# Performance work log

Measured on AMD Instinct MI355X. Metric: run time of the kernel, lower is better.

## Reference

```python
"""Hybrid streaming-encoder residual layer (chunk-causal, CHUNK = 64 frames).

Per layer (post-norm with DeepNorm residual scaling, alpha = (2*DEPTH)^(1/4)):
  1. x <- LN(alpha*x + 0.5*SwiGLU_1(x))                     macaron half-step FFN
  2. one combined projection of x -> [gMLP u | gMLP v | q | k | v | gate_a | gate_b]
     branch A: chunked gMLP spatial gating unit, 8 channel groups of 128, 128x128
               position-mixing matrix per group, block-lower-triangular at chunk granularity
     branch B: differential attention, 8 heads, ALiBi distance penalty, block-causal chunk mask
     each branch projected to D_MODEL, merged with per-channel sigmoid gates, one output projection
     x <- LN(alpha*x + W_o(sig(g_a)*A + sig(g_b)*B))
  3. x <- LN(alpha*x + 0.5*SwiGLU_2(x))                     macaron half-step FFN
  4. x <- LN(alpha*x + sigmoid(x W_g) * (p[i] W_p))         gated per-layer embedding

Inputs: x (BATCH, SEQ, D_MODEL), p (DEPTH, BATCH, SEQ, 256), per-layer parameters stacked over DEPTH.
Output: (BATCH, SEQ, D_MODEL).
"""
import math
import jax, jax.numpy as jnp
from jax import lax
import numpy as np

D_MODEL = 2048
BATCH = 4
SEQ = 4096
DEPTH = 1

CHUNK = 64
D_FF = 5632
P_DIM = 256
SGU_BLOCK = 128
SGU_GROUPS = 8
SGU_GROUP_DIM = 128
SGU_WIDTH = SGU_GROUPS * SGU_GROUP_DIM
N_HEADS = 8
HEAD_DIM = 64
V_HEAD_DIM = 2 * HEAD_DIM
QK_WIDTH = N_HEADS * 2 * HEAD_DIM
ATTN_WIDTH = N_HEADS * V_HEAD_DIM
Q_BLOCK = 128
IN_COLS = 2 * SGU_WIDTH + 2 * QK_WIDTH + ATTN_WIDTH + 2 * D_MODEL
ALPHA = (2 * DEPTH) ** 0.25
BETA = (8 * DEPTH) ** -0.25
LN_EPS = 1e-5


def layer_norm(x, g, b):
    xf = x.astype(jnp.float32)
    mu = jnp.mean(xf, axis=-1, keepdims=True)
    var = jnp.mean(jnp.square(xf - mu), axis=-1, keepdims=True)
    y = (xf - mu) * lax.rsqrt(var + LN_EPS)
    return (y * g.astype(jnp.float32) + b.astype(jnp.float32)).astype(x.dtype)


def swiglu(x, w_gu, w_down):
    gate, up = jnp.split(x @ w_gu, 2, axis=-1)
    return (jax.nn.silu(gate) * up) @ w_down


def gmlp_sgu(u, v, ln_g, ln_b, w_s, b_s):
    """u, v: (B, S, SGU_WIDTH). out = u * (W_s v_norm + b) per 128-position block and channel group."""
    B, S, _ = u.shape
    v = layer_norm(v, ln_g, ln_b)
    pos = jnp.arange(SGU_BLOCK)
    allowed = (pos[None, :] // CHUNK) <= (pos[:, None] // CHUNK)
    w = jnp.where(allowed[None], w_s, jnp.zeros_like(w_s))
    vb = v.reshape(B, S // SGU_BLOCK, SGU_BLOCK, SGU_GROUPS, SGU_GROUP_DIM)
    s = jnp.einsum('gts,bnsgc->bntgc', w, vb) + b_s.T[None, None, :, :, None]
    return u * s.reshape(B, S, SGU_WIDTH)


def diff_attention(q, k, v, lam, slopes):
    """q, k: (B, S, H, 2, HEAD_DIM); v: (B, S, H, V_HEAD_DIM) -> (B, S, H, V_HEAD_DIM).
    A = softmax(q1 k1^T/sqrt(d) - ALiBi) - lam * softmax(q2 k2^T/sqrt(d) - ALiBi), block-causal over chunks."""
    B, S, H = q.shape[0], q.shape[1], q.shape[2]
    nq = S // Q_BLOCK
    scale = HEAD_DIM ** -0.5
    qb = q.reshape(B, nq, Q_BLOCK, H, 2, HEAD_DIM).transpose(1, 0, 2, 3, 4, 5)
    kpos = jnp.arange(S)

    def block(args):
        qi, qblk = args
        tpos = qi * Q_BLOCK + jnp.arange(Q_BLOCK)
        s = jnp.einsum('bqhmd,bkhmd->bhmqk', qblk, k).astype(jnp.float32) * scale
        dist = jnp.abs(tpos[:, None] - kpos[None, :]).astype(jnp.float32)
        allowed = (kpos[None, :] // CHUNK) <= (tpos[:, None] // CHUNK)
        s = s - slopes[None, :, None, None, None] * dist
        s = jnp.where(allowed, s, -jnp.inf)
        probs = jax.nn.softmax(s, axis=-1)
        a = probs[:, :, 0] - lam * probs[:, :, 1]
        return jnp.einsum('bhqk,bkhe->bqhe', a.astype(v.dtype), v)

    out = lax.map(block, (jnp.arange(nq), qb))
    return out.transpose(1, 0, 2, 3, 4).reshape(B, S, H, V_HEAD_DIM)


def head_rms_norm(o, g):
    of = o.astype(jnp.float32)
    y = of * lax.rsqrt(jnp.mean(jnp.square(of), axis=-1, keepdims=True) + LN_EPS)
    return (y * g.reshape(N_HEADS, V_HEAD_DIM).astype(jnp.float32)).astype(o.dtype)


def setup_inputs(seed: int = 0) -> dict:
    key = jax.random.key(seed)
    ks = iter(jax.random.split(key, 40))
    f32 = jnp.float32
    L = DEPTH

    def nrm(shape, scale):
        return jax.random.normal(next(ks), shape, f32) * scale

    def gain(shape):
        return 1.0 + nrm(shape, 0.05)

    def bias(shape):
        return nrm(shape, 0.02)

    return {
        "x": nrm((BATCH, SEQ, D_MODEL), 1.0),
        "p": nrm((DEPTH, BATCH, SEQ, P_DIM), 1.0),
        "ffn1_w_gu": nrm((L, D_MODEL, 2 * D_FF), D_MODEL ** -0.5),
        "ffn1_w_down": nrm((L, D_FF, D_MODEL), BETA * D_FF ** -0.5),
        "ln1_g": gain((L, D_MODEL)),
        "ln1_b": bias((L, D_MODEL)),
        "w_in": nrm((L, D_MODEL, IN_COLS), D_MODEL ** -0.5),
        "sgu_ln_g": gain((L, SGU_WIDTH)),
        "sgu_ln_b": bias((L, SGU_WIDTH)),
        "sgu_w": nrm((L, SGU_GROUPS, SGU_BLOCK, SGU_BLOCK), SGU_BLOCK ** -0.5),
        "sgu_b": 1.0 + nrm((L, SGU_GROUPS, SGU_BLOCK), 0.1),
        "lam_q1": nrm((L, HEAD_DIM), 0.1),
        "lam_k1": nrm((L, HEAD_DIM), 0.1),
        "lam_q2": nrm((L, HEAD_DIM), 0.1),
        "lam_k2": nrm((L, HEAD_DIM), 0.1),
        "attn_norm_g": gain((L, ATTN_WIDTH)),
        "w_branch_a": nrm((L, SGU_WIDTH, D_MODEL), SGU_WIDTH ** -0.5),
        "w_branch_b": nrm((L, ATTN_WIDTH, D_MODEL), ATTN_WIDTH ** -0.5),
        "w_out": nrm((L, D_MODEL, D_MODEL), BETA * D_MODEL ** -0.5),
        "ln2_g": gain((L, D_MODEL)),
        "ln2_b": bias((L, D_MODEL)),
        "ffn2_w_gu": nrm((L, D_MODEL, 2 * D_FF), D_MODEL ** -0.5),
        "ffn2_w_down": nrm((L, D_FF, D_MODEL), BETA * D_FF ** -0.5),
        "ln3_g": gain((L, D_MODEL)),
        "ln3_b": bias((L, D_MODEL)),
        "w_pe_gate": nrm((L, D_MODEL, D_MODEL), D_MODEL ** -0.5),
        "w_pe_proj": nrm((L, P_DIM, D_MODEL), BETA * P_DIM ** -0.5),
        "ln4_g": gain((L, D_MODEL)),
        "ln4_b": bias((L, D_MODEL)),
    }


def reference(x, p, ffn1_w_gu, ffn1_w_down, ln1_g, ln1_b, w_in, sgu_ln_g, sgu_ln_b,
              sgu_w, sgu_b, lam_q1, lam_k1, lam_q2, lam_k2, attn_norm_g, w_branch_a,
              w_branch_b, w_out, ln2_g, ln2_b, ffn2_w_gu, ffn2_w_down, ln3_g, ln3_b,
              w_pe_gate, w_pe_proj, ln4_g, ln4_b):
    B, S, _ = x.shape
    slopes = jnp.asarray(2.0 ** (-8.0 * np.arange(1, N_HEADS + 1) / N_HEADS), dtype=jnp.float32)
    splits = np.cumsum([SGU_WIDTH, SGU_WIDTH, QK_WIDTH, QK_WIDTH, ATTN_WIDTH, D_MODEL]).tolist()
    for i in range(DEPTH):
        lam_init = 0.8 - 0.6 * math.exp(-0.3 * i)
        x = layer_norm(ALPHA * x + 0.5 * swiglu(x, ffn1_w_gu[i], ffn1_w_down[i]), ln1_g[i], ln1_b[i])
        proj = x @ w_in[i]
        u, v, q, k, val, g_a, g_b = jnp.split(proj, splits, axis=-1)
        y_a = gmlp_sgu(jax.nn.gelu(u), jax.nn.gelu(v), sgu_ln_g[i], sgu_ln_b[i], sgu_w[i], sgu_b[i])
        lam = (jnp.exp(jnp.sum(lam_q1[i].astype(jnp.float32) * lam_k1[i].astype(jnp.float32)))
               - jnp.exp(jnp.sum(lam_q2[i].astype(jnp.float32) * lam_k2[i].astype(jnp.float32)))
               + lam_init)
        o = diff_attention(q.reshape(B, S, N_HEADS, 2, HEAD_DIM),
                           k.reshape(B, S, N_HEADS, 2, HEAD_DIM),
                           val.reshape(B, S, N_HEADS, V_HEAD_DIM), lam, slopes)
        y_b = (head_rms_norm(o, attn_norm_g[i]) * (1.0 - lam_init)).reshape(B, S, ATTN_WIDTH)
        merged = jax.nn.sigmoid(g_a) * (y_a @ w_branch_a[i]) + jax.nn.sigmoid(g_b) * (y_b @ w_branch_b[i])
        x = layer_norm(ALPHA * x + merged @ w_out[i], ln2_g[i], ln2_b[i])
        x = layer_norm(ALPHA * x + 0.5 * swiglu(x, ffn2_w_gu[i], ffn2_w_down[i]), ln3_g[i], ln3_b[i])
        e = jax.nn.sigmoid(x @ w_pe_gate[i]) * (p[i] @ w_pe_proj[i])
        x = layer_norm(ALPHA * x + e, ln4_g[i], ln4_b[i])
    return x
```

## Files before the change

### kernel.hip

```cpp
#include <hip/hip_runtime.h>
#include <hip/hip_cooperative_groups.h>
#include <cstdio>
#include <cstdint>
namespace cg = cooperative_groups;

#define LAS __attribute__((address_space(3)))
typedef unsigned short bf16_t;
typedef short bf16x8 __attribute__((ext_vector_type(8)));
typedef float f32x2 __attribute__((ext_vector_type(2)));
typedef float f32x4 __attribute__((ext_vector_type(4)));
typedef float f32x16 __attribute__((ext_vector_type(16)));
typedef unsigned u32x2 __attribute__((ext_vector_type(2)));
typedef unsigned u32x4 __attribute__((ext_vector_type(4)));
typedef __bf16 bf16x2_t __attribute__((ext_vector_type(2)));

constexpr int DM = 2048, SEQ = 4096, NB = 4, MROWS = NB * SEQ, DFF = 5632, PDIM = 256;
constexpr int PCOLS = 8192;
constexpr int PC_U = 0, PC_V = 1024, PC_Q = 2048, PC_K = 3072, PC_GA = 4096, PC_GB = 6144;
constexpr float LN_EPS = 1e-5f;
constexpr float ALPHA = 1.189207115002721f;
constexpr float QSCALE = 0.125f * 1.4426950408889634f;

constexpr size_t MiB = 1u << 20;
constexpr size_t WS_WGU = 1 * MiB;
constexpr size_t WS_WD = 45 * MiB;
constexpr size_t WS_WIN = 67 * MiB;
constexpr size_t WS_WA = 103 * MiB;
constexpr size_t WS_WB = 107 * MiB;
constexpr size_t WS_WOUT = 111 * MiB;
constexpr size_t WS_WG = 119 * MiB;
constexpr size_t WS_WP = 127 * MiB;
constexpr size_t WS_XB = 128 * MiB;
constexpr size_t WS_PB = 192 * MiB;
constexpr size_t WS_BIG = 200 * MiB;
constexpr size_t WS_PE = 376 * MiB;
constexpr size_t WS_VT = 456 * MiB;
constexpr size_t WS_END = 488 * MiB;

constexpr int LDS_BYTES = 147456;

__device__ __forceinline__ unsigned cvtpk(float lo, float hi) { f32x2 v = {lo, hi}; bf16x2_t b = __builtin_convertvector(v, bf16x2_t); return __builtin_bit_cast(unsigned, b); }
__device__ __forceinline__ float bflo(unsigned w) { return __uint_as_float(w << 16); }
__device__ __forceinline__ float bfhi(unsigned w) { return __uint_as_float(w & 0xffff0000u); }
__device__ __forceinline__ float sigm(float x) { return __builtin_amdgcn_rcpf(1.f + __builtin_amdgcn_exp2f(-1.4426950408889634f * x)); }
__device__ __forceinline__ float gelu_t(float x) { return x * sigm(1.5957691216057308f * (x + 0.044715f * x * x * x)); }
__device__ __forceinline__ float wave_sum(float v) {
#pragma unroll
    for (int o = 1; o < 64; o <<= 1) v += __shfl_xor(v, o);
    return v;
}
#define MFMA32(a, b, c) __builtin_amdgcn_mfma_f32_32x32x16_bf16((a), (b), (c), 0, 0, 0)

namespace pg8 {
constexpr int BM = 256, BK = 64, HALF = 128, HTB = HALF * BK * 2, STAGE_BYTES = 8 * HTB, NXCD = 8, WGM = 8;
__host__ __device__ __forceinline__ int lds_byte(int r, int c) { const int st = (r >> 4) * 2 + (c >> 5), rr = r & 15, cc = c & 31, ob = rr * 64 + cc * 2; return st * 1024 + (ob ^ (((ob >> 9) & 1) << 5)); }
__host__ __device__ __forceinline__ void stage_rc(int b, int& R, int& C) { const int st = b / 1024, sb = b % 1024, swz = sb ^ (((sb >> 9) & 1) << 5); R = (st >> 1) * 16 + swz / 64; C = (st & 1) * 32 + (swz % 64) / 2; }
__host__ __device__ __forceinline__ int perm32(int rho) { const int n = rho >> 4, i = rho & 15; return 8 * (i >> 2) + 4 * n + (i & 3); }

struct Unit { int pm, pn; };
struct Gemm { const bf16_t* A; const bf16_t* Bt; int M, N, K, lda, ldb; };

struct StaticOrder {
    int nM, nN, nwg, G, c;
    __device__ void init(int M, int N, int G_, int c_) { nM = M / BM; nN = N / BM; nwg = nM * nN; G = G_; c = c_; }
    __device__ bool next(int i, Unit& u) const {
        const long L = (long)i * G + c; if (L >= nwg) return false;
        int wgid = (int)L; { const int q = nwg / NXCD, r = nwg % NXCD, xcd = wgid % NXCD, off = wgid / NXCD; wgid = (xcd < r ? xcd * (q + 1) : r * (q + 1) + (xcd - r) * q) + off; }
        const int nig = WGM * nN, gid = wgid / nig, fm = gid * WGM, gsz = (nM - fm) < WGM ? (nM - fm) : WGM;
        u.pm = fm + ((wgid % nig) % gsz); u.pn = (wgid % nig) / gsz; return true;
    }
};

typedef f32x4 Acc[2][2][4][2];

struct EpiBf16 {
    static constexpr bool PERM = true;
    bf16_t* O; int ldc;
    __device__ __forceinline__ void operator()(const Acc& acc, const Unit& u, int wr, int wc, int fr, int fq) const {
        const int row0 = u.pm * BM + wr * 64 + fr, col0 = u.pn * BM + wc * 32 + 8 * fq;
#pragma unroll
        for (int ai = 0; ai < 2; ++ai)
#pragma unroll
            for (int m = 0; m < 4; ++m) { bf16_t* rowp = O + (size_t)(row0 + ai * HALF + m * 16) * ldc + col0;
#pragma unroll
                for (int bj = 0; bj < 2; ++bj) { const f32x4 v0 = acc[ai][bj][m][0], v1 = acc[ai][bj][m][1];
                    u32x4 w; w.x = cvtpk(v0[0], v0[1]); w.y = cvtpk(v0[2], v0[3]); w.z = cvtpk(v1[0], v1[1]); w.w = cvtpk(v1[2], v1[3]);
                    *(u32x4*)(rowp + bj * HALF) = w; } }
    }
};
struct EpiSwiGLU {
    static constexpr bool PERM = true;
    bf16_t* O; int ldc;
    __device__ __forceinline__ void operator()(const Acc& acc, const Unit& u, int wr, int wc, int fr, int fq) const {
        const int row0 = u.pm * BM + wr * 64 + fr, col0 = u.pn * HALF + wc * 32 + 8 * fq;
#pragma unroll
        for (int ai = 0; ai < 2; ++ai)
#pragma unroll
            for (int m = 0; m < 4; ++m) { bf16_t* rowp = O + (size_t)(row0 + ai * HALF + m * 16) * ldc + col0;
                float h[8];
#pragma unroll
                for (int n = 0; n < 2; ++n)
#pragma unroll
                    for (int j = 0; j < 4; ++j) { const float g = acc[ai][0][m][n][j], up = acc[ai][1][m][n][j]; h[n * 4 + j] = g * sigm(g) * up; }
                u32x4 w; w.x = cvtpk(h[0], h[1]); w.y = cvtpk(h[2], h[3]); w.z = cvtpk(h[4], h[5]); w.w = cvtpk(h[6], h[7]);
                *(u32x4*)rowp = w; }
    }
};
struct EpiProj {
    static constexpr bool PERM = true;
    bf16_t* O; int ldc;
    __device__ __forceinline__ void operator()(const Acc& acc, const Unit& u, int wr, int wc, int fr, int fq) const {
        const int row0 = u.pm * BM + wr * 64 + fr, col0 = u.pn * BM + wc * 32 + 8 * fq;
        const int mode = u.pn < 8 ? 0 : (u.pn < 12 ? 1 : (u.pn < 16 ? 2 : 3));
#pragma unroll
        for (int ai = 0; ai < 2; ++ai)
#pragma unroll
            for (int m = 0; m < 4; ++m) { bf16_t* rowp = O + (size_t)(row0 + ai * HALF + m * 16) * ldc + col0;
#pragma unroll
                for (int bj = 0; bj < 2; ++bj) { float h[8];
#pragma unroll
                    for (int n = 0; n < 2; ++n)
#pragma unroll
                        for (int j = 0; j < 4; ++j) { const float x = acc[ai][bj][m][n][j];
                            h[n * 4 + j] = mode == 0 ? gelu_t(x) : (mode == 1 ? x * QSCALE : (mode == 2 ? x : sigm(x))); }
                    u32x4 w; w.x = cvtpk(h[0], h[1]); w.y = cvtpk(h[2], h[3]); w.z = cvtpk(h[4], h[5]); w.w = cvtpk(h[6], h[7]);
                    *(u32x4*)(rowp + bj * HALF) = w; } }
    }
};
struct EpiGate {
    static constexpr bool PERM = true;
    const bf16_t* G; const bf16_t* T; bf16_t* O; int ld;
    __device__ __forceinline__ void operator()(const Acc& acc, const Unit& u, int wr, int wc, int fr, int fq) const {
        const int row0 = u.pm * BM + wr * 64 + fr, col0 = u.pn * BM + wc * 32 + 8 * fq;
#pragma unroll
        for (int ai = 0; ai < 2; ++ai)
#pragma unroll
            for (int m = 0; m < 4; ++m) { const size_t off = (size_t)(row0 + ai * HALF + m * 16) * ld + col0;
#pragma unroll
                for (int bj = 0; bj < 2; ++bj) { const u32x4 gw = *(const u32x4*)(G + off + bj * HALF);
                    u32x4 tw = (u32x4){0u, 0u, 0u, 0u}; if (T) tw = *(const u32x4*)(T + off + bj * HALF);
                    const f32x4 v0 = acc[ai][bj][m][0], v1 = acc[ai][bj][m][1];
                    u32x4 w;
                    w.x = cvtpk(bflo(tw.x) + bflo(gw.x) * v0[0], bfhi(tw.x) + bfhi(gw.x) * v0[1]);
                    w.y = cvtpk(bflo(tw.y) + bflo(gw.y) * v0[2], bfhi(tw.y) + bfhi(gw.y) * v0[3]);
                    w.z = cvtpk(bflo(tw.z) + bflo(gw.z) * v1[0], bfhi(tw.z) + bfhi(gw.z) * v1[1]);
                    w.w = cvtpk(bflo(tw.w) + bflo(gw.w) * v1[2], bfhi(tw.w) + bfhi(gw.w) * v1[3]);
                    *(u32x4*)(O + off + bj * HALF) = w; }
                asm volatile("" ::: "memory"); }
    }
};
template <int MODE> struct EpiRes {
    static constexpr bool PERM = false;
    const float* base; float* out; const bf16_t* PE; int ldc; float a, s;
    __device__ __forceinline__ void operator()(const Acc& acc, const Unit& u, int wr, int wc, int fr, int fq) const {
        const int row0 = u.pm * BM + wr * 64 + fr, col0 = u.pn * BM + wc * 32 + 4 * fq;
#pragma unroll
        for (int ai = 0; ai < 2; ++ai)
#pragma unroll
            for (int m = 0; m < 4; ++m) { const size_t off = (size_t)(row0 + ai * HALF + m * 16) * ldc + col0;
#pragma unroll
                for (int bj = 0; bj < 2; ++bj)
#pragma unroll
                    for (int n = 0; n < 2; ++n) { const size_t o2 = off + bj * HALF + n * 16; const f32x4 bs = *(const f32x4*)(base + o2); f32x4 v = acc[ai][bj][m][n];
                        if (MODE == 1) { const u32x2 pw = *(const u32x2*)(PE + o2);
                            v = (f32x4){sigm(v[0]) * bflo(pw.x), sigm(v[1]) * bfhi(pw.x), sigm(v[2]) * bflo(pw.y), sigm(v[3]) * bfhi(pw.y)}; }
                        *(f32x4*)(out + o2) = bs * a + v * s; }
                asm volatile("" ::: "memory"); }
    }
};

template <class Epi>
__device__ __forceinline__ void gemm_phase(LAS unsigned char* lds, const Gemm g, const StaticOrder& S, const Epi& E) {
    const int tid = threadIdx.x, wid = __builtin_amdgcn_readfirstlane(tid >> 6), lane = tid & 63, wr = wid >> 2, wc = wid & 3, fr = lane & 15, fq = lane >> 4;
    const int K = g.K, nt = K / BK;
    unsigned voffA[2], voffB[2];
#pragma unroll
    for (int i = 0; i < 2; ++i) { int R, C; stage_rc(tid * 16 + i * 8192, R, C); const int Rb = Epi::PERM ? ((R & ~31) + perm32(R & 31)) : R;
        voffA[i] = (unsigned)(R * g.lda + C) * 2u; voffB[i] = (unsigned)(Rb * g.ldb + C) * 2u; }
    const size_t kstep = (size_t)(BK * 2);
    const size_t hA = (size_t)HALF * g.lda * 2, hB = (size_t)HALF * g.ldb * 2;
    const size_t tA = 2 * hA, tB = 2 * hB;
    const unsigned ldsw = (unsigned)wid * 1024u;
    const int aoff = lds_byte(wr * 64 + fr, fq * 8), boff = lds_byte(wc * 32 + fr, fq * 8);
#define PG8_SA(b, h) (((b) * 2 + (h)) * HTB)
#define PG8_SB(b, h) ((4 + (b) * 2 + (h)) * HTB)
#define PG8_STAGE(bufoff, gbase, voff) do { _Pragma("unroll") for (int _i = 0; _i < 2; ++_i) \
        __builtin_amdgcn_global_load_lds((const unsigned*)((const char*)(gbase) + (voff)[_i]), (LAS unsigned*)(lds + (bufoff) + ldsw + _i * 8192), 16, 0, 0); } while (0)
#define PG8_LDA(dst, b, h) do { _Pragma("unroll") for (int m = 0; m < 4; ++m) _Pragma("unroll") for (int k = 0; k < 2; ++k) dst[m][k] = *(const LAS bf16x8*)(lds + PG8_SA(b, h) + aoff + m * 2048 + k * 1024); } while (0)
#define PG8_LDB(dst, b, h) do { _Pragma("unroll") for (int n = 0; n < 2; ++n) _Pragma("unroll") for (int k = 0; k < 2; ++k) dst[n][k] = *(const LAS bf16x8*)(lds + PG8_SB(b, h) + boff + n * 2048 + k * 1024); } while (0)
#define PG8_MMA(ai, bj, At, Bt) do { __builtin_amdgcn_s_setprio(1); _Pragma("unroll") for (int m = 0; m < 4; ++m) _Pragma("unroll") for (int n = 0; n < 2; ++n) _Pragma("unroll") for (int k = 0; k < 2; ++k) \
        acc[ai][bj][m][n] = __builtin_amdgcn_mfma_f32_16x16x32_bf16(Bt[n][k], At[m][k], acc[ai][bj][m][n], 0, 0, 0); __builtin_amdgcn_s_setprio(0); } while (0)
#define PG8_WAIT_V(n) asm volatile("s_waitcnt vmcnt(" #n ")" ::: "memory")
#define PG8_WAIT_L(n) asm volatile("s_waitcnt lgkmcnt(" #n ")" ::: "memory")
#define PG8_BAR __builtin_amdgcn_s_barrier()
#define PG8_SCHED __builtin_amdgcn_sched_barrier(0)
    Unit cur, nxt; int ui = 0;
    if (!S.next(0, cur)) return;
    Acc acc;
#pragma unroll
    for (int a = 0; a < 2; ++a)
#pragma unroll
        for (int b = 0; b < 2; ++b)
#pragma unroll
            for (int m = 0; m < 4; ++m)
#pragma unroll
                for (int n = 0; n < 2; ++n) acc[a][b][m][n] = (f32x4){0.f, 0.f, 0.f, 0.f};
    bf16x8 At[4][2], B0[2][2], B1[2][2];
    const char* cA = (const char*)g.A + (size_t)cur.pm * tA; const char* cB = (const char*)g.Bt + (size_t)cur.pn * tB;
    PG8_STAGE(PG8_SB(0, 0), cB, voffB); PG8_STAGE(PG8_SB(0, 1), cB + hB, voffB); PG8_STAGE(PG8_SA(0, 0), cA, voffA); PG8_STAGE(PG8_SA(0, 1), cA + hA, voffA);
    if (wr == 1) PG8_BAR;
    PG8_WAIT_V(2); PG8_BAR;
    PG8_STAGE(PG8_SB(1, 0), cB + kstep, voffB); PG8_STAGE(PG8_SA(1, 0), cA + kstep, voffA); PG8_STAGE(PG8_SB(1, 1), cB + hB + kstep, voffB);
    PG8_WAIT_V(6); PG8_BAR;
    for (;;) {
        const bool has_next = S.next(ui + 1, nxt);
        const char* nA = has_next ? (const char*)g.A + (size_t)nxt.pm * tA : cA; const char* nB = has_next ? (const char*)g.Bt + (size_t)nxt.pn * tB : cB;
        for (int t = 0; t < nt; t += 2) {
            const bool last = (t == nt - 2);
            const char* a1 = cA + (size_t)(t + 1) * kstep;
            const char* a2 = last ? nA : cA + (size_t)(t + 2) * kstep; const char* b2 = last ? nB : cB + (size_t)(t + 2) * kstep;
            const char* a3 = a2 + kstep; const char* b3 = b2 + kstep;
            PG8_LDB(B0, 0, 0); PG8_LDB(B1, 0, 1); PG8_SCHED; PG8_LDA(At, 0, 0); PG8_STAGE(PG8_SA(1, 1), a1 + hA, voffA);
            PG8_WAIT_V(8); PG8_WAIT_L(0); PG8_BAR; PG8_MMA(0, 0, At, B0); PG8_MMA(0, 1, At, B1); PG8_BAR; PG8_SCHED;
            PG8_LDA(At, 0, 1); PG8_STAGE(PG8_SB(0, 0), b2, voffB); PG8_STAGE(PG8_SB(0, 1), b2 + hB, voffB); PG8_STAGE(PG8_SA(0, 0), a2, voffA);
            PG8_WAIT_V(8); PG8_WAIT_L(0); PG8_BAR; PG8_MMA(1, 0, At, B0); PG8_MMA(1, 1, At, B1); PG8_BAR; PG8_SCHED;
            PG8_LDB(B0, 1, 0); PG8_LDB(B1, 1, 1); PG8_SCHED; PG8_LDA(At, 1, 0); PG8_STAGE(PG8_SA(0, 1), a2 + hA, voffA);
            PG8_WAIT_V(8); PG8_WAIT_L(0); PG8_BAR; PG8_MMA(0, 0, At, B0); PG8_MMA(0, 1, At, B1); PG8_BAR; PG8_SCHED;
            PG8_LDA(At, 1, 1); PG8_STAGE(PG8_SB(1, 0), b3, voffB); PG8_STAGE(PG8_SB(1, 1), b3 + hB, voffB); PG8_STAGE(PG8_SA(1, 0), a3, voffA);
            PG8_WAIT_V(8); PG8_WAIT_L(0); PG8_BAR; PG8_MMA(1, 0, At, B0); PG8_MMA(1, 1, At, B1); PG8_BAR; PG8_SCHED;
        }
        if (wr == 0) PG8_BAR;
        E(acc, cur, wr, wc, fr, fq);
        if (!has_next) break;
#pragma unroll
        for (int a = 0; a < 2; ++a)
#pragma unroll
            for (int b = 0; b < 2; ++b)
#pragma unroll
                for (int m = 0; m < 4; ++m)
#pragma unroll
                    for (int n = 0; n < 2; ++n) acc[a][b][m][n] = (f32x4){0.f, 0.f, 0.f, 0.f};
        cur = nxt; cA = nA; cB = nB; ++ui;
        if (wr == 1) PG8_BAR;
    }
    PG8_WAIT_V(0);
    PG8_BAR;
#undef PG8_SA
#undef PG8_SB
#undef PG8_STAGE
#undef PG8_LDA
#undef PG8_LDB
#undef PG8_MMA
#undef PG8_WAIT_V
#undef PG8_WAIT_L
#undef PG8_BAR
#undef PG8_SCHED
}
}

template <class Map>
__device__ __forceinline__ void transpose_w(const float* __restrict__ W, int K, int N, bf16_t* WT, Map map, LAS float* scr, int gw, int NGW, int lane) {
    const int nblk = N / 64, nitems = (K / 64) * nblk;
    for (int it = gw; it < nitems; it += NGW) {
        const int kb = it / nblk, nb = it % nblk, k0 = kb * 64, n0 = nb * 64;
        const int l16 = lane & 15, l4 = lane >> 4;
#pragma unroll 4
        for (int i = 0; i < 16; ++i) { const int kk = 4 * i + l4; const f32x4 v = *(const f32x4*)(W + (size_t)(k0 + kk) * N + n0 + 4 * l16);
            LAS float* d = scr + kk * 65 + 4 * l16; d[0] = v[0]; d[1] = v[1]; d[2] = v[2]; d[3] = v[3]; }
        asm volatile("s_waitcnt lgkmcnt(0)" ::: "memory");
        const int c = lane & 7; const int drow0 = map(n0);
#pragma unroll
        for (int j = 0; j < 8; ++j) { const int n = (lane >> 3) + 8 * j; const LAS float* s = scr + (8 * c) * 65 + n;
            u32x4 o; o.x = cvtpk(s[0], s[65]); o.y = cvtpk(s[2 * 65], s[3 * 65]); o.z = cvtpk(s[4 * 65], s[5 * 65]); o.w = cvtpk(s[6 * 65], s[7 * 65]);
            *(u32x4*)(WT + (size_t)(drow0 + n) * K + k0 + 8 * c) = o; }
        asm volatile("s_waitcnt lgkmcnt(0)" ::: "memory");
    }
}
struct MapId { __device__ __forceinline__ int operator()(int n0) const { return n0; } };
struct MapGU { __device__ __forceinline__ int operator()(int n0) const { const int bj = n0 / DFF, j = n0 % DFF; return (j / 128) * 256 + bj * 128 + (j % 128); } };
struct MapIn { __device__ __forceinline__ int operator()(int n0) const { return n0 < 4096 ? n0 : (n0 < 5120 ? n0 + 4096 : n0 - 1024); } };

__device__ __forceinline__ void cvt_flat(const float* __restrict__ src, bf16_t* dst, size_t n, int gt, int NGT) {
    for (size_t i = (size_t)gt * 8; i < n; i += (size_t)NGT * 8) { const f32x4 a = *(const f32x4*)(src + i), b = *(const f32x4*)(src + i + 4);
        u32x4 w; w.x = cvtpk(a[0], a[1]); w.y = cvtpk(a[2], a[3]); w.z = cvtpk(b[0], b[1]); w.w = cvtpk(b[2], b[3]); *(u32x4*)(dst + i) = w; }
}

template <bool WB> __device__ __forceinline__ void ln_row(float* row, const float* __restrict__ g, const float* __restrict__ b, bf16_t* xb, int lane) {
    f32x4* xr = (f32x4*)row + lane;
    f32x4 v[8]; float s = 0.f;
#pragma unroll
    for (int j = 0; j < 8; ++j) { v[j] = xr[64 * j]; s += (v[j][0] + v[j][1]) + (v[j][2] + v[j][3]); }
    const float mean = wave_sum(s) * (1.f / DM); float s2 = 0.f;
#pragma unroll
    for (int j = 0; j < 8; ++j) { v[j] = v[j] - mean; s2 += (v[j][0] * v[j][0] + v[j][1] * v[j][1]) + (v[j][2] * v[j][2] + v[j][3] * v[j][3]); }
    const float rstd = 1.f / sqrtf(wave_sum(s2) * (1.f / DM) + LN_EPS);
    u32x2* o8 = (u32x2*)xb + lane;
#pragma unroll
    for (int j = 0; j < 8; ++j) { const f32x4 gg = ((const f32x4*)g)[lane + 64 * j], bb = ((const f32x4*)b)[lane + 64 * j]; const f32x4 o = v[j] * rstd * gg + bb;
        xr[64 * j] = o; if (WB) { u32x2 w; w.x = cvtpk(o[0], o[1]); w.y = cvtpk(o[2], o[3]); o8[64 * j] = w; } }
}

namespace att {
constexpr int KPB = 272, VPB = 144;
constexpr int KBUF = 64 * KPB, VBUF = 128 * VPB, BUFB = KBUF + VBUF;

template <bool DIAG>
__device__ __forceinline__ void tile_step(const LAS unsigned char* kb, const LAS unsigned char* vb, const bf16x8 (&qf)[4], f32x16 (&O)[4], float& m_run, float& l_run,
                                          float sl2, int kv0, int qrow, int m, int r32, int hi) {
    f32x16 S0, S1;
    if (DIAG) { S0 = (f32x16){}; S1 = (f32x16){}; }
    else {
        const float b8 = sl2 * (float)(8 * hi);
#pragma unroll
        for (int r = 0; r < 16; ++r) { S0[r] = fmaf(sl2, (float)(16 * (r >> 3) + (r & 7)), b8); S1[r] = S0[r]; }
    }
    const int prow = (r32 & 19) | ((r32 & 4) << 1) | ((r32 & 8) >> 1);
    const LAS unsigned char* kp = kb + prow * KPB + (m * 64 + 8 * hi) * 2;
#pragma unroll
    for (int d0 = 0; d0 < 4; ++d0) { const bf16x8 k0 = *(const LAS bf16x8*)(kp + d0 * 32), k1 = *(const LAS bf16x8*)(kp + 32 * KPB + d0 * 32);
        S0 = MFMA32(k0, qf[d0], S0); S1 = MFMA32(k1, qf[d0], S1); }
    float ref0, ref1, mx, off;
    if (DIAG) {
        const float kbase = (float)(kv0 + 8 * hi - qrow);
#pragma unroll
        for (int r = 0; r < 16; ++r) { const float cr = (float)(16 * (r >> 3) + (r & 7)); S0[r] = fmaf(-fabsf(kbase + cr), sl2, S0[r]); S1[r] = fmaf(-fabsf(kbase + 32.f + cr), sl2, S1[r]); }
        mx = fmaxf(S0[0], S1[0]);
#pragma unroll
        for (int r = 1; r < 16; ++r) mx = fmaxf(mx, fmaxf(S0[r], S1[r]));
        off = sl2 * (float)qrow;
    } else {
        float m0 = S0[0], m1 = S1[0];
#pragma unroll
        for (int r = 1; r < 16; ++r) { m0 = fmaxf(m0, S0[r]); m1 = fmaxf(m1, S1[r]); }
        mx = fmaxf(m0, m1 + 32.f * sl2);
        off = sl2 * (float)kv0;
    }
    mx = fmaxf(mx, __shfl_xor(mx, 32));
    const float m_new = fmaxf(m_run, mx + off);
    ref0 = m_new - off; ref1 = DIAG ? ref0 : ref0 - 32.f * sl2;
    const float alpha = __builtin_amdgcn_exp2f(m_run - m_new); m_run = m_new;
    float ps = 0.f;
#pragma unroll
    for (int r = 0; r < 16; ++r) { S0[r] = __builtin_amdgcn_exp2f(S0[r] - ref0); S1[r] = __builtin_amdgcn_exp2f(S1[r] - ref1); ps += S0[r] + S1[r]; }
    l_run = l_run * alpha + ps;
    if (__any(alpha != 1.0f)) {
#pragma unroll
        for (int d = 0; d < 4; ++d)
#pragma unroll
            for (int r = 0; r < 16; ++r) O[d][r] *= alpha;
    }
    bf16x8 pf[4];
    { u32x4 p;
      p.x = cvtpk(S0[0], S0[1]); p.y = cvtpk(S0[2], S0[3]); p.z = cvtpk(S0[4], S0[5]); p.w = cvtpk(S0[6], S0[7]); pf[0] = __builtin_bit_cast(bf16x8, p);
      p.x = cvtpk(S0[8], S0[9]); p.y = cvtpk(S0[10], S0[11]); p.z = cvtpk(S0[12], S0[13]); p.w = cvtpk(S0[14], S0[15]); pf[1] = __builtin_bit_cast(bf16x8, p);
      p.x = cvtpk(S1[0], S1[1]); p.y = cvtpk(S1[2], S1[3]); p.z = cvtpk(S1[4], S1[5]); p.w = cvtpk(S1[6], S1[7]); pf[2] = __builtin_bit_cast(bf16x8, p);
      p.x = cvtpk(S1[8], S1[9]); p.y = cvtpk(S1[10], S1[11]); p.z = cvtpk(S1[12], S1[13]); p.w = cvtpk(S1[14], S1[15]); pf[3] = __builtin_bit_cast(bf16x8, p); }
    const LAS unsigned char* vp = vb + r32 * VPB + hi * 16;
#pragma unroll
    for (int d = 0; d < 4; ++d)
#pragma unroll
        for (int j = 0; j < 4; ++j) { const bf16x8 vf = *(const LAS bf16x8*)(vp + d * 32 * VPB + j * 32); O[d] = MFMA32(vf, pf[j], O[d]); }
}

__device__ __forceinline__ void attn_unit(LAS unsigned char* lds, bf16_t* PROJ, const bf16_t* __restrict__ VT, const float* __restrict__ gnorm, float lam,
                                          int b, int h, int qb, int tid, int wid, int lane) {
    const int r32 = lane & 31, hi = lane >> 5, m = wid & 1, qsub = wid >> 1;
    const int qrow = qb * 128 + qsub * 32 + r32;
    const int cq = 2 * qb + (qsub >> 1), NT = 2 * qb + 2;
    const float sl2 = __builtin_amdgcn_exp2f(-(float)(h + 1)) * 1.4426950408889634f;
    const size_t rowbase = (size_t)b * SEQ;
    bf16x8 qf[4];
    { const bf16_t* qp = PROJ + (rowbase + qrow) * PCOLS + PC_Q + h * 128 + m * 64 + 8 * hi;
#pragma unroll
      for (int d0 = 0; d0 < 4; ++d0) qf[d0] = *(const bf16x8*)(qp + 16 * d0); }
    const bf16_t* kg = PROJ + rowbase * PCOLS + PC_K + h * 128;
    const bf16_t* vg = VT + (size_t)(h * 128) * MROWS + rowbase;
    u32x4 pk0, pk1, pv0, pv1;
#define ATT_GLOAD(t) do { const int c0 = to_, c1 = to_ + 512; \
        pk0 = *(const u32x4*)(kg + (size_t)((t) * 64 + (c0 >> 4)) * PCOLS + (c0 & 15) * 8); pk1 = *(const u32x4*)(kg + (size_t)((t) * 64 + (c1 >> 4)) * PCOLS + (c1 & 15) * 8); \
        pv0 = *(const u32x4*)(vg + (size_t)(c0 >> 3) * MROWS + (t) * 64 + (c0 & 7) * 8); pv1 = *(const u32x4*)(vg + (size_t)(c1 >> 3) * MROWS + (t) * 64 + (c1 & 7) * 8); } while (0)
#define ATT_LSTORE(buf) do { const int c0 = to_, c1 = to_ + 512; LAS unsigned char* base_ = lds + (buf) * BUFB; \
        *(LAS u32x4*)(base_ + (c0 >> 4) * KPB + (c0 & 15) * 16) = pk0; *(LAS u32x4*)(base_ + (c1 >> 4) * KPB + (c1 & 15) * 16) = pk1; \
        *(LAS u32x4*)(base_ + KBUF + (c0 >> 3) * VPB + (c0 & 7) * 16) = pv0; *(LAS u32x4*)(base_ + KBUF + (c1 >> 3) * VPB + (c1 & 7) * 16) = pv1; } while (0)
    f32x16 O[4];
#pragma unroll
    for (int d = 0; d < 4; ++d) O[d] = (f32x16){};
    float m_run = -1e30f, l_run = 0.f;
    { int to_ = tid; asm volatile("" : "+v"(to_)); ATT_GLOAD(0); ATT_LSTORE(0); }
    __syncthreads();
#pragma unroll 1
    for (int t = 0; t < NT; ++t) {
        int to_ = tid, lo_ = lane; asm volatile("" : "+v"(to_), "+v"(lo_));
        const int r32o = lo_ & 31, hio = lo_ >> 5;
        if (t + 1 < NT) ATT_GLOAD(t + 1);
        const LAS unsigned char* kb = lds + (t & 1) * BUFB;
        if (t < cq) tile_step<false>(kb, kb + KBUF, qf, O, m_run, l_run, sl2, t * 64, qrow, m, r32o, hio);
        else if (t == cq) tile_step<true>(kb, kb + KBUF, qf, O, m_run, l_run, sl2, t * 64, qrow, m, r32o, hio);
        if (t + 1 < NT) ATT_LSTORE((t + 1) & 1);
        __syncthreads();
    }
#undef ATT_GLOAD
#undef ATT_LSTORE
    l_run += __shfl_xor(l_run, 32);
    const float inv = 1.f / l_run;
    LAS float* ex = (LAS float*)lds + qsub * 4096;
    if (m == 1) {
#pragma unroll
        for (int d = 0; d < 4; ++d)
#pragma unroll
            for (int r = 0; r < 16; ++r) ex[(d * 16 + r) * 64 + lane] = O[d][r] * inv;
    }
    __syncthreads();
    if (m == 0) {
        float ss = 0.f;
#pragma unroll
        for (int d = 0; d < 4; ++d)
#pragma unroll
            for (int r = 0; r < 16; ++r) { const float o = O[d][r] * inv - lam * ex[(d * 16 + r) * 64 + lane]; O[d][r] = o; ss += o * o; }
        ss += __shfl_xor(ss, 32);
        const float rs = 0.8f / sqrtf(ss * (1.f / 128.f) + LN_EPS);
        bf16_t* yp = PROJ + (rowbase + qrow) * PCOLS + PC_Q + h * 128 + 4 * hi;
        const float* gp = gnorm + h * 128 + 4 * hi;
#pragma unroll
        for (int d = 0; d < 4; ++d)
#pragma unroll
            for (int rq = 0; rq < 4; ++rq) { const int dd = d * 32 + 8 * rq; const f32x4 gv = *(const f32x4*)(gp + dd);
                u32x2 w; w.x = cvtpk(O[d][4 * rq] * rs * gv[0], O[d][4 * rq + 1] * rs * gv[1]); w.y = cvtpk(O[d][4 * rq + 2] * rs * gv[2], O[d][4 * rq + 3] * rs * gv[3]);
                *(u32x2*)(yp + dd) = w; }
    }
    __syncthreads();
}
}

__device__ __forceinline__ void sgu_unit(LAS unsigned char* lds, bf16_t* PROJ, const float* __restrict__ lng, const float* __restrict__ lnb, const float* __restrict__ sw, const float* __restrict__ sb,
                                         int nb, int gp, int tid, int wid, int lane) {
    constexpr int TP = 272;
    LAS f32x2* stat = (LAS f32x2*)(lds + 40960);
    const int r32 = lane & 31, hi = lane >> 5;
    for (int rr = 0; rr < 16; ++rr) {
        const int row = wid * 16 + rr; const bf16_t* vp = PROJ + (size_t)(nb * 128 + row) * PCOLS + PC_V + 8 * lane;
        const u32x4 a = *(const u32x4*)vp, c = *(const u32x4*)(vp + 512);
        float x[16] = {bflo(a.x), bfhi(a.x), bflo(a.y), bfhi(a.y), bflo(a.z), bfhi(a.z), bflo(a.w), bfhi(a.w), bflo(c.x), bfhi(c.x), bflo(c.y), bfhi(c.y), bflo(c.z), bfhi(c.z), bflo(c.w), bfhi(c.w)};
        float s = 0.f;
#pragma unroll
        for (int e = 0; e < 16; ++e) s += x[e];
        const float mean = wave_sum(s) * (1.f / 1024.f); float q = 0.f;
#pragma unroll
        for (int e = 0; e < 16; ++e) { const float d = x[e] - mean; q += d * d; }
        const float rstd = 1.f / sqrtf(wave_sum(q) * (1.f / 1024.f) + LN_EPS);
        if (lane == 0) stat[row] = (f32x2){mean, rstd};
    }
    __syncthreads();
    for (int gi = 0; gi < 2; ++gi) {
        const int g = 2 * gp + gi;
#pragma unroll
        for (int i = 0; i < 4; ++i) { const int c = tid + 512 * i, s = c >> 4, cc = c & 15;
            const u32x4 raw = *(const u32x4*)(PROJ + (size_t)(nb * 128 + s) * PCOLS + PC_V + g * 128 + 8 * cc);
            const f32x2 st = stat[s];
            const f32x4 g0 = *(const f32x4*)(lng + g * 128 + 8 * cc), g1 = *(const f32x4*)(lng + g * 128 + 8 * cc + 4), b0 = *(const f32x4*)(lnb + g * 128 + 8 * cc), b1 = *(const f32x4*)(lnb + g * 128 + 8 * cc + 4);
            float y[8] = {bflo(raw.x), bfhi(raw.x), bflo(raw.y), bfhi(raw.y), bflo(raw.z), bfhi(raw.z), bflo(raw.w), bfhi(raw.w)};
#pragma unroll
            for (int e = 0; e < 8; ++e) { const float gg = e < 4 ? g0[e & 3] : g1[e & 3], bb = e < 4 ? b0[e & 3] : b1[e & 3]; const float v = (y[e] - st[0]) * st[1] * gg + bb;
                *(LAS bf16_t*)(lds + (8 * cc + e) * TP + s * 2) = (bf16_t)(cvtpk(v, 0.f) & 0xffffu); } }
        __syncthreads();
        const int tblk = wid & 3, cb0 = (wid >> 2) * 2;
        f32x16 acc0 = (f32x16){}, acc1 = (f32x16){};
        const int nk = tblk < 2 ? 4 : 8;
        const float* wp = sw + (size_t)g * 16384 + (size_t)(tblk * 32 + r32) * 128 + 8 * hi;
        for (int k0 = 0; k0 < nk; ++k0) { const f32x4 w0 = *(const f32x4*)(wp + 16 * k0), w1 = *(const f32x4*)(wp + 16 * k0 + 4);
            u32x4 p; p.x = cvtpk(w0[0], w0[1]); p.y = cvtpk(w0[2], w0[3]); p.z = cvtpk(w1[0], w1[1]); p.w = cvtpk(w1[2], w1[3]); const bf16x8 wf = __builtin_bit_cast(bf16x8, p);
            const bf16x8 v0 = *(const LAS bf16x8*)(lds + (cb0 * 32 + r32) * TP + (16 * k0 + 8 * hi) * 2), v1 = *(const LAS bf16x8*)(lds + ((cb0 + 1) * 32 + r32) * TP + (16 * k0 + 8 * hi) * 2);
            acc0 = MFMA32(v0, wf, acc0); acc1 = MFMA32(v1, wf, acc1); }
        const int t = tblk * 32 + r32; const float bias = sb[g * 128 + t];
        bf16_t* up = PROJ + (size_t)(nb * 128 + t) * PCOLS + PC_U + g * 128 + 4 * hi;
#pragma unroll
        for (int cbi = 0; cbi < 2; ++cbi)
#pragma unroll
            for (int rq = 0; rq < 4; ++rq) { const int c = (cb0 + cbi) * 32 + 8 * rq; const u32x2 uu = *(const u32x2*)(up + c);
                const float a0 = cbi ? acc1[4 * rq] : acc0[4 * rq], a1 = cbi ? acc1[4 * rq + 1] : acc0[4 * rq + 1], a2 = cbi ? acc1[4 * rq + 2] : acc0[4 * rq + 2], a3 = cbi ? acc1[4 * rq + 3] : acc0[4 * rq + 3];
                u32x2 w; w.x = cvtpk(bflo(uu.x) * (a0 + bias), bfhi(uu.x) * (a1 + bias)); w.y = cvtpk(bflo(uu.y) * (a2 + bias), bfhi(uu.y) * (a3 + bias));
                *(u32x2*)(up + c) = w; }
        __syncthreads();
    }
}

struct Args { const float* in[29]; float* out; unsigned char* ws; int ph_lo, ph_hi; };
constexpr int NPHASE = 15;

__global__ void __launch_bounds__(512, 2) mega_fwd(Args args) {
    extern __shared__ __attribute__((aligned(16))) unsigned char lds_raw[];
    LAS unsigned char* lds = (LAS unsigned char*)lds_raw;
    cg::grid_group grid = cg::this_grid();
    const int tid = threadIdx.x, lane = tid & 63, wid = __builtin_amdgcn_readfirstlane(tid >> 6);
    const int G = gridDim.x, bx = blockIdx.x;
    const int gw = bx * 8 + wid, NGW = G * 8, gt = bx * 512 + tid, NGT = G * 512;
    unsigned char* ws = args.ws;
    const float* x_in = args.in[0];
    float* R = args.out;
    bf16_t* WGU = (bf16_t*)(ws + WS_WGU); bf16_t* WD = (bf16_t*)(ws + WS_WD); bf16_t* WIN = (bf16_t*)(ws + WS_WIN);
    bf16_t* WA = (bf16_t*)(ws + WS_WA); bf16_t* WB = (bf16_t*)(ws + WS_WB); bf16_t* WOUT = (bf16_t*)(ws + WS_WOUT); bf16_t* WG = (bf16_t*)(ws + WS_WG); bf16_t* WP = (bf16_t*)(ws + WS_WP);
    bf16_t* XB = (bf16_t*)(ws + WS_XB); bf16_t* PB = (bf16_t*)(ws + WS_PB);
    bf16_t* PROJ = (bf16_t*)(ws + WS_BIG); bf16_t* HB = (bf16_t*)(ws + WS_BIG); bf16_t* PE = (bf16_t*)(ws + WS_PE); bf16_t* VT = (bf16_t*)(ws + WS_VT);
    const int lo = args.ph_lo, hi = args.ph_hi;
#ifndef PHMASK
#define PHMASK 0x7fff
#endif
#define IN(k) (((PHMASK >> (k)) & 1) && lo <= (k) && (k) < hi)
#define SEAM(k) do { if (IN(k) && IN((k) + 1)) grid.sync(); } while (0)
    LAS float* scr = (LAS float*)(lds + wid * 16640);

    if (IN(0)) {
        transpose_w(args.in[2], DM, 2 * DFF, WGU, MapGU(), scr, gw, NGW, lane);
        transpose_w(args.in[3], DFF, DM, WD, MapId(), scr, (gw + 512) % NGW, NGW, lane);
        transpose_w(args.in[6], DM, 9216, WIN, MapIn(), scr, gw, NGW, lane);
        transpose_w(args.in[16], 1024, DM, WA, MapId(), scr, (gw + 1024) % NGW, NGW, lane);
        transpose_w(args.in[17], 1024, DM, WB, MapId(), scr, (gw + 1536) % NGW, NGW, lane);
        transpose_w(args.in[18], DM, DM, WOUT, MapId(), scr, gw, NGW, lane);
        transpose_w(args.in[25], DM, DM, WG, MapId(), scr, gw, NGW, lane);
        transpose_w(args.in[26], PDIM, DM, WP, MapId(), scr, (gw + 768) % NGW, NGW, lane);
        cvt_flat(x_in, XB, (size_t)MROWS * DM, gt, NGT);
        cvt_flat(args.in[1], PB, (size_t)MROWS * PDIM, gt, NGT);
    }
    SEAM(0);
    if (IN(1)) { pg8::Gemm g{XB, WGU, MROWS, 2 * DFF, DM, DM, DM}; pg8::StaticOrder S; S.init(MROWS, 2 * DFF, G, bx); pg8::EpiSwiGLU E{HB, DFF}; pg8::gemm_phase(lds, g, S, E); }
    SEAM(1);
    if (IN(2)) { pg8::Gemm g{HB, WD, MROWS, DM, DFF, DFF, DFF}; pg8::StaticOrder S; S.init(MROWS, DM, G, bx); pg8::EpiRes<0> E{x_in, R, nullptr, DM, ALPHA, 0.5f}; pg8::gemm_phase(lds, g, S, E); }
    SEAM(2);
    if (IN(3)) {
        for (int r = gw; r < MROWS; r += NGW) ln_row<true>(R + (size_t)r * DM, args.in[4], args.in[5], XB + (size_t)r * DM, lane);
        transpose_w(args.in[21], DM, 2 * DFF, WGU, MapGU(), scr, gw, NGW, lane);
        transpose_w(args.in[22], DFF, DM, WD, MapId(), scr, (gw + 512) % NGW, NGW, lane);
    }
    SEAM(3);
    if (IN(4)) {
        { pg8::Gemm g{XB, WIN, MROWS, PCOLS, DM, DM, DM}; pg8::StaticOrder S; S.init(MROWS, PCOLS, G, bx); pg8::EpiProj E{PROJ, PCOLS}; pg8::gemm_phase(lds, g, S, E); }
        { pg8::Gemm g{WIN + (size_t)8192 * DM, XB, 1024, MROWS, DM, DM, DM}; pg8::StaticOrder S; S.init(1024, MROWS, G, bx); pg8::EpiBf16 E{VT, MROWS}; pg8::gemm_phase(lds, g, S, E); }
    }
    SEAM(4);
    if (IN(5)) {
        float lam;
        { const float a = args.in[11][lane] * args.in[12][lane], c = args.in[13][lane] * args.in[14][lane];
          lam = __expf(wave_sum(a)) - __expf(wave_sum(c)) + 0.2f; }
#pragma unroll 1
        for (int it = 0; it < 4; ++it) { const int pid = bx + G * (it >> 1); if (pid >= 512) break; const int bh = pid >> 4, s = pid & 15;
            att::attn_unit(lds, PROJ, VT, args.in[15], lam, bh >> 3, bh & 7, (it & 1) ? s : 31 - s, tid, wid, lane); }
        for (int un = bx; un < 512; un += G) sgu_unit(lds, PROJ, args.in[7], args.in[8], args.in[9], args.in[10], un >> 2, un & 3, tid, wid, lane);
    }
    SEAM(5);
    if (IN(6)) { pg8::Gemm g{PROJ + PC_U, WA, MROWS, DM, 1024, PCOLS, 1024}; pg8::StaticOrder S; S.init(MROWS, DM, G, bx); pg8::EpiGate E{PROJ + PC_GA, nullptr, PROJ + PC_GA, PCOLS}; pg8::gemm_phase(lds, g, S, E); }
    SEAM(6);
    if (IN(7)) { pg8::Gemm g{PROJ + PC_Q, WB, MROWS, DM, 1024, PCOLS, 1024}; pg8::StaticOrder S; S.init(MROWS, DM, G, bx); pg8::EpiGate E{PROJ + PC_GB, PROJ + PC_GA, PROJ + PC_GA, PCOLS}; pg8::gemm_phase(lds, g, S, E); }
    SEAM(7);
    if (IN(8)) { pg8::Gemm g{PROJ + PC_GA, WOUT, MROWS, DM, DM, PCOLS, DM}; pg8::StaticOrder S; S.init(MROWS, DM, G, bx); pg8::EpiRes<0> E{R, R, nullptr, DM, ALPHA, 1.0f}; pg8::gemm_phase(lds, g, S, E); }
    SEAM(8);
    if (IN(9)) { for (int r = gw; r < MROWS; r += NGW) ln_row<true>(R + (size_t)r * DM, args.in[19], args.in[20], XB + (size_t)r * DM, lane); }
    SEAM(9);
    if (IN(10)) {
        { pg8::Gemm g{PB, WP, MROWS, DM, PDIM, PDIM, PDIM}; pg8::StaticOrder S; S.init(MROWS, DM, G, bx); pg8::EpiBf16 E{PE, DM}; pg8::gemm_phase(lds, g, S, E); }
        { pg8::Gemm g{XB, WGU, MROWS, 2 * DFF, DM, DM, DM}; pg8::StaticOrder S; S.init(MROWS, 2 * DFF, G, bx); pg8::EpiSwiGLU E{HB, DFF}; pg8::gemm_phase(lds, g, S, E); }
    }
    SEAM(10);
    if (IN(11)) { pg8::Gemm g{HB, WD, MROWS, DM, DFF, DFF, DFF}; pg8::StaticOrder S; S.init(MROWS, DM, G, bx); pg8::EpiRes<0> E{R, R, nullptr, DM, ALPHA, 0.5f}; pg8::gemm_phase(lds, g, S, E); }
    SEAM(11);
    if (IN(12)) { for (int r = gw; r < MROWS; r += NGW) ln_row<true>(R + (size_t)r * DM, args.in[23], args.in[24], XB + (size_t)r * DM, lane); }
    SEAM(12);
    if (IN(13)) { pg8::Gemm g{XB, WG, MROWS, DM, DM, DM, DM}; pg8::StaticOrder S; S.init(MROWS, DM, G, bx); pg8::EpiRes<1> E{R, R, PE, DM, ALPHA, 1.0f}; pg8::gemm_phase(lds, g, S, E); }
    SEAM(13);
    if (IN(14)) { for (int r = gw; r < MROWS; r += NGW) ln_row<false>(R + (size_t)r * DM, args.in[27], args.in[28], nullptr, lane); }
#undef IN
#undef SEAM
}

#ifndef MK_SPLIT
#define MK_SPLIT 0
#endif
extern "C" void kernel_launch(void* const* d_in, const int* in_sizes, int n_in, void* d_out, int out_size, void* d_ws, size_t ws_size, hipStream_t stream) {
    static int grid = 0;
    if (grid == 0) {
        if (n_in != 29 || out_size != MROWS * DM || ws_size < WS_END) { fprintf(stderr, "kernel_launch: unexpected shapes (n_in %d out %d ws %zu)\n", n_in, out_size, ws_size); grid = -1; return; }
        int dev = 0, cus = 0, per_cu = 0;
        hipGetDevice(&dev); hipDeviceGetAttribute(&cus, hipDeviceAttributeMultiprocessorCount, dev);
        if (hipFuncSetAttribute((const void*)mega_fwd, hipFuncAttributeMaxDynamicSharedMemorySize, LDS_BYTES) != hipSuccess) { fprintf(stderr, "kernel_launch: hipFuncSetAttribute failed\n"); grid = -1; return; }
        if (hipOccupancyMaxActiveBlocksPerMultiprocessor(&per_cu, (const void*)mega_fwd, 512, LDS_BYTES) != hipSuccess || per_cu < 1) { fprintf(stderr, "kernel_launch: occupancy query gave %d\n", per_cu); per_cu = 1; }
        (void)hipGetLastError();
        grid = cus * 1;
    }
    if (grid < 0) return;
    Args a{};
    for (int i = 0; i < 29; ++i) a.in[i] = (const float*)d_in[i];
    a.out = (float*)d_out; a.ws = (unsigned char*)d_ws;
#if MK_SPLIT
    for (int p = 0; p < NPHASE; ++p) { a.ph_lo = p; a.ph_hi = p + 1; hipLaunchKernelGGL(mega_fwd, dim3(grid), dim3(512), LDS_BYTES, stream, a); }
#else
    a.ph_lo = 0; a.ph_hi = NPHASE;
    void* kargs[] = {&a};
    hipError_t e = hipLaunchCooperativeKernel((const void*)mega_fwd, dim3(grid), dim3(512), kargs, LDS_BYTES, stream);
    if (e != hipSuccess) fprintf(stderr, "cooperative launch failed: %s (grid %d)\n", hipGetErrorString(e), grid);
#endif
}
```

Baseline: 4.147 ms.

## Replace cooperative grid syncs with hierarchical per-XCD atomic barrier

```diff
diff --git a/kernel.hip b/kernel.hip
--- a/kernel.hip
+++ b/kernel.hip
@@ -22,6 +22,7 @@
 constexpr float QSCALE = 0.125f * 1.4426950408889634f;
 
 constexpr size_t MiB = 1u << 20;
+constexpr size_t WS_CTL = 0, CTL_ZERO_BYTES = 65536;
 constexpr size_t WS_WGU = 1 * MiB;
 constexpr size_t WS_WD = 45 * MiB;
 constexpr size_t WS_WIN = 67 * MiB;
@@ -484,6 +485,75 @@
     }
 }
 
+
+#define RLX_AGENT __ATOMIC_RELAXED, __HIP_MEMORY_SCOPE_AGENT
+#define XB_TMO      128
+#define XB_XCNT(j)  (256  + 64 * (j))
+#define XB_XSUB(j)  (1280 + 64 * (j))
+#define XB_XGEN(j)  (2304 + 64 * (j))
+#define XB_TOP      3328
+#define XB_TOPGEN   3392
+#define XCD_BAR_WORDS 3456
+#define XB_SPIN_CAP (1u << 18)
+
+__device__ __forceinline__ unsigned xb_ld(unsigned* p)              { return __hip_atomic_load(p, __ATOMIC_RELAXED, __HIP_MEMORY_SCOPE_AGENT); }
+__device__ __forceinline__ unsigned xb_add(unsigned* p, unsigned v) { return __hip_atomic_fetch_add(p, v, __ATOMIC_RELAXED, __HIP_MEMORY_SCOPE_AGENT); }
+__device__ __forceinline__ unsigned xb_xcc_id() { return (unsigned)__builtin_amdgcn_s_getreg((3 << 11) | 20) & 0xFu; }
+#define XB_SPIN(cond, bar) do { unsigned _sp = 0; while (cond) { __builtin_amdgcn_s_sleep(1); \
+    if ((++_sp & 255u) == 0u) { if (xb_ld(&(bar)[XB_TMO])) break; if (_sp > XB_SPIN_CAP) { atomicAdd(&(bar)[XB_TMO], 1u); break; } } } } while (0)
+
+struct XcdBarrier {
+    unsigned* bar; unsigned x;
+    volatile LAS unsigned* st;
+};
+
+__device__ __forceinline__ XcdBarrier xcd_barrier_post(unsigned* bar, volatile LAS unsigned* st) {
+    XcdBarrier b; b.bar = bar; b.x = xb_xcc_id(); b.st = st;
+    if (threadIdx.x == 0) (void)xb_add(&bar[XB_XCNT(b.x)], 1u);
+    return b;
+}
+__device__ __forceinline__ void xcd_barrier_complete(unsigned* bar, unsigned x, unsigned& nloc, unsigned& nx) {
+    const unsigned G = gridDim.x * gridDim.y * gridDim.z;
+    unsigned sum, cnt, mine, sp = 0u;
+    for (;;) {
+        sum = 0u; cnt = 0u; mine = 0u;
+#pragma unroll
+        for (unsigned j = 0; j < 16; ++j) { const unsigned c = xb_ld(&bar[XB_XCNT(j)]); sum += c; cnt += (c > 0u) ? 1u : 0u; mine = (j == x) ? c : mine; }
+        if (sum == G) break;
+        __builtin_amdgcn_s_sleep(1);
+        if ((++sp & 255u) == 0u) { if (xb_ld(&bar[XB_TMO])) break; if (sp > XB_SPIN_CAP) { atomicAdd(&bar[XB_TMO], 1u); break; } }
+    }
+    nloc = mine > 0u ? mine : 1u; nx = cnt > 0u ? cnt : 1u;
+}
+
+__device__ __forceinline__ void xcd_barrier(const XcdBarrier& b) {
+    asm volatile("s_waitcnt vmcnt(0)" ::: "memory");
+    __syncthreads();
+    if (threadIdx.x == 0) {
+        unsigned* bar = b.bar;
+        __builtin_amdgcn_s_waitcnt(0);
+        unsigned nloc = b.st[0], nx = b.st[1];
+        if (nloc == 0u) { xcd_barrier_complete(bar, b.x, nloc, nx); b.st[0] = nloc; b.st[1] = nx; }
+        const unsigned old = xb_add(&bar[XB_XSUB(b.x)], 1u);
+        const unsigned gen = old / nloc;
+        if (old + 1u == (gen + 1u) * nloc) {
+            __builtin_amdgcn_fence(__ATOMIC_RELEASE, "agent");
+            asm volatile("s_waitcnt vmcnt(0)" ::: "memory");
+            const unsigned og = xb_add(&bar[XB_TOP], 1u);
+            const unsigned tg = og / nx;
+            if (og + 1u == (tg + 1u) * nx) xb_add(&bar[XB_TOPGEN], 1u);
+            else XB_SPIN(xb_ld(&bar[XB_TOPGEN]) == tg, bar);
+            __builtin_amdgcn_fence(__ATOMIC_ACQUIRE, "agent");
+            xb_add(&bar[XB_XGEN(b.x)], 1u);
+            asm volatile("s_waitcnt vmcnt(0)" ::: "memory");
+        } else {
+            XB_SPIN(xb_ld(&bar[XB_XGEN(b.x)]) == gen, bar);
+            __builtin_amdgcn_fence(__ATOMIC_ACQUIRE, "agent");
+            asm volatile("s_waitcnt vmcnt(0)" ::: "memory");
+        }
+    }
+    __syncthreads();
+}
 struct Args { const float* in[29]; float* out; unsigned char* ws; int ph_lo, ph_hi; };
 constexpr int NPHASE = 15;
 
@@ -502,11 +572,15 @@
     bf16_t* XB = (bf16_t*)(ws + WS_XB); bf16_t* PB = (bf16_t*)(ws + WS_PB);
     bf16_t* PROJ = (bf16_t*)(ws + WS_BIG); bf16_t* HB = (bf16_t*)(ws + WS_BIG); bf16_t* PE = (bf16_t*)(ws + WS_PE); bf16_t* VT = (bf16_t*)(ws + WS_VT);
     const int lo = args.ph_lo, hi = args.ph_hi;
+    volatile LAS unsigned* bst = (volatile LAS unsigned*)(lds + LDS_BYTES - 64);
+    if (tid < 16) bst[tid] = 0u;
+    __syncthreads();
+    XcdBarrier bar = xcd_barrier_post((unsigned*)(ws + WS_CTL), bst);
 #ifndef PHMASK
 #define PHMASK 0x7fff
 #endif
 #define IN(k) (((PHMASK >> (k)) & 1) && lo <= (k) && (k) < hi)
-#define SEAM(k) do { if (IN(k) && IN((k) + 1)) grid.sync(); } while (0)
+#define SEAM(k) do { if (IN(k) && IN((k) + 1)) { if ((k) == 0) grid.sync(); else xcd_barrier(bar); } } while (0)
     LAS float* scr = (LAS float*)(lds + wid * 16640);
 
     if (IN(0)) {
@@ -586,6 +660,7 @@
         grid = cus * 1;
     }
     if (grid < 0) return;
+    if (hipMemsetAsync((char*)d_ws + WS_CTL, 0, CTL_ZERO_BYTES, stream) != hipSuccess) { fprintf(stderr, "kernel_launch: memset failed\n"); return; }
     Args a{};
     for (int i = 0; i < 29; ++i) a.in[i] = (const float*)d_in[i];
     a.out = (float*)d_out; a.ws = (unsigned char*)d_ws;
```

Measured after the change: 3.873 ms. -6.6%, faster.
